# Optimization experiments

Measured on AMD Instinct MI355X. Metric: run time of the kernel, lower is better.

## Reference

```python
import jax, jax.numpy as jnp
from jax import lax
import numpy as np

D_MODEL = 1024
BATCH = 2
SEQ = 8192
DEPTH = 2
DEC_BATCH = 8
DEC_SEQ = 4096

GRID_W = 64
NA_HEAD_DIM = 32
NA_HEADS = D_MODEL // NA_HEAD_DIM
NA_ROWS = 8
NA_COLS = 16
NA_Q_COLS = 16
NA_K_COLS = NA_Q_COLS + NA_COLS
RWKV_HEAD_DIM = 64
RWKV_HEADS = D_MODEL // RWKV_HEAD_DIM
DECAY_LORA = 64
ICLR_LORA = 64
GATE_LORA = 160
GN_EPS = 64e-5
D_FF = 2816
N_EXPERTS = 8
TOP_K = 2
D_EXPERT = 3584
LN_EPS = 1e-5
N_EVEN = (DEPTH + 1) // 2
N_ODD = DEPTH // 2
ALPHA = (2 * DEPTH) ** 0.25
BETA = (8 * DEPTH) ** -0.25


def layer_norm(x, g, b):
    xf = x.astype(jnp.float32)
    xc = xf - jnp.mean(xf, axis=-1, keepdims=True)
    var = jnp.mean(xc * xc, axis=-1, keepdims=True)
    return (xc * lax.rsqrt(var + LN_EPS) * g.astype(jnp.float32) + b.astype(jnp.float32)).astype(x.dtype)


def _na_column_layout():
    n_cb = GRID_W // NA_Q_COLS
    q_cols = np.arange(GRID_W).reshape(n_cb, NA_Q_COLS)
    q_start = np.clip(q_cols - NA_COLS // 2, 0, GRID_W - NA_COLS)
    blk_start = np.clip(np.arange(n_cb) * NA_Q_COLS - NA_COLS // 2, 0, GRID_W - NA_K_COLS)
    key_cols = blk_start[:, None] + np.arange(NA_K_COLS)
    kc = key_cols[:, None, :]
    valid = (kc >= q_start[..., None]) & (kc < q_start[..., None] + NA_COLS)
    dc_idx = np.clip(kc - q_cols[..., None] + NA_COLS - 1, 0, 2 * NA_COLS - 2)
    return key_cols, valid, dc_idx


def neighbourhood_attention(x, w_qkv, rpb, w_o):
    b, l, d = x.shape
    rows = l // GRID_W
    kr = min(NA_ROWS, rows)
    n_cb = GRID_W // NA_Q_COLS
    key_cols, valid, dc_idx = _na_column_layout()
    qkv = jnp.einsum('bld,de->ble', x, w_qkv).reshape(b, rows, GRID_W, 3, NA_HEADS, NA_HEAD_DIM)
    q = qkv[:, :, :, 0] * (NA_HEAD_DIM ** -0.5)
    k = qkv[:, :, :, 1]
    v = qkv[:, :, :, 2]
    mask = np.broadcast_to(valid[:, :, None, :], (n_cb, NA_Q_COLS, kr, NA_K_COLS)).reshape(n_cb, NA_Q_COLS, kr * NA_K_COLS)

    def row_block(r):
        rs = jnp.clip(r - kr // 2, 0, rows - kr)
        q_r = lax.dynamic_index_in_dim(q, r, axis=1, keepdims=False).reshape(b, n_cb, NA_Q_COLS, NA_HEADS, NA_HEAD_DIM)

        def gather(t):
            t_r = lax.dynamic_slice_in_dim(t, rs, kr, axis=1)[:, :, key_cols]
            return jnp.moveaxis(t_r, 2, 1).reshape(b, n_cb, kr * NA_K_COLS, NA_HEADS, NA_HEAD_DIM)

        k_blk = gather(k)
        v_blk = gather(v)
        dr_idx = rs + jnp.arange(kr) - r + NA_ROWS - 1
        bias = rpb[:, dr_idx][:, :, dc_idx]
        bias = jnp.transpose(bias, (0, 2, 3, 1, 4)).reshape(NA_HEADS, n_cb, NA_Q_COLS, kr * NA_K_COLS)
        s = jnp.einsum('bcqhd,bckhd->bhcqk', q_r, k_blk).astype(jnp.float32) + bias.astype(jnp.float32)
        s = jnp.where(mask, s, -jnp.inf)
        p = jax.nn.softmax(s, axis=-1).astype(v.dtype)
        o = jnp.einsum('bhcqk,bckhd->bcqhd', p, v_blk)
        return o.reshape(b, GRID_W, d)

    out = lax.map(row_block, jnp.arange(rows))
    out = jnp.moveaxis(out, 0, 1).reshape(b, l, d)
    return jnp.einsum('bld,de->ble', out, w_o)


def _delta_rule_scan(r, w, k, v, a, bb, reverse):
    def step(S, inp):
        r_t, w_t, k_t, v_t, a_t, b_t = inp
        sa = jnp.einsum('bhvk,bhk->bhv', S, a_t)
        S = S * w_t[:, :, None, :] + sa[..., None] * b_t[:, :, None, :] + v_t[..., None] * k_t[:, :, None, :]
        return S, jnp.einsum('bhvk,bhk->bhv', S, r_t)
    s0 = jnp.zeros(r.shape[1:3] + (RWKV_HEAD_DIM, RWKV_HEAD_DIM), jnp.float32)
    _, y = lax.scan(step, s0, (r, w, k, v, a, bb), reverse=reverse)
    return jnp.moveaxis(y, 0, 1)


def rwkv7_bidirectional(x, mu, w_rkv, w0, w1, w2, a0, a1, a2, g1, g2, k_k, k_a, r_k, lnx_g, lnx_b, w_o):
    b, l, d = x.shape
    f32 = jnp.float32
    xp = jnp.pad(x, ((0, 0), (1, 1), (0, 0)))
    xx = 0.5 * (xp[:, :-2] + xp[:, 2:]) - x
    mix = lambda i: x + xx * mu[i]
    r, k, v = jnp.einsum('nbld,nde->nble', jnp.stack([mix(0), mix(2), mix(3)]), w_rkv)
    wl = w0[:, None, None, :] + jnp.einsum('zblr,zrd->zbld', jnp.tanh(jnp.einsum('bld,zdr->zblr', mix(1), w1)), w2)
    decay = jnp.exp(-jnp.exp(-jax.nn.softplus(-wl.astype(f32)) - 0.5))
    a = jax.nn.sigmoid((a0[:, None, None, :] + jnp.einsum('zblr,zrd->zbld', jnp.einsum('bld,zdr->zblr', mix(4), a1), a2)).astype(f32))
    g = jnp.einsum('blr,rd->bld', jax.nn.sigmoid(jnp.einsum('bld,dr->blr', mix(5), g1)), g2)
    heads = lambda t: t.reshape(t.shape[:-1] + (RWKV_HEADS, RWKV_HEAD_DIM))
    rf, kf, vf = heads(r.astype(f32)), heads(k.astype(f32)), heads(v.astype(f32))
    kk = heads(k.astype(f32) * k_k.astype(f32))
    kk = kk / jnp.maximum(jnp.sqrt(jnp.sum(kk * kk, axis=-1, keepdims=True)), 1e-12)
    a_h = heads(a)
    k_dir = kf[None] * (1.0 + (a_h - 1.0) * heads(k_a.astype(f32)))
    bb = kk[None] * a_h
    decay = heads(decay)
    tm = lambda t: jnp.moveaxis(t, 1, 0)
    r_t, v_t, na_t = tm(rf), tm(vf), tm(-kk)
    y_f = _delta_rule_scan(r_t, tm(decay[0]), tm(k_dir[0]), v_t, na_t, tm(bb[0]), reverse=False)
    y_b = _delta_rule_scan(r_t, tm(decay[1]), tm(k_dir[1]), v_t, na_t, tm(bb[1]), reverse=True)
    y = y_f + y_b
    yc = y - jnp.mean(y, axis=-1, keepdims=True)
    yn = (yc * lax.rsqrt(jnp.mean(yc * yc, axis=-1, keepdims=True) + GN_EPS)).reshape(b, l, d)
    yn = yn * lnx_g.astype(f32) + lnx_b.astype(f32)
    bonus = (jnp.sum(rf * (k_dir[0] + k_dir[1]) * r_k.astype(f32), axis=-1, keepdims=True) * vf).reshape(b, l, d)
    out = ((yn + bonus) * g.astype(f32)).astype(x.dtype)
    return jnp.einsum('bld,de->ble', out, w_o)


def swiglu(x, w_gate, w_up, w_down):
    h = jax.nn.silu(jnp.einsum('bld,df->blf', x, w_gate)) * jnp.einsum('bld,df->blf', x, w_up)
    return jnp.einsum('blf,fd->bld', h, w_down)


def moe_swiglu(x, w_router, b_router, w_gate, w_up, w_down):
    logits = jnp.einsum('bld,de->ble', x, w_router).astype(jnp.float32) + b_router.astype(jnp.float32)
    top_v, top_i = lax.top_k(logits, TOP_K)
    gates = jax.nn.softmax(top_v, axis=-1)
    combine = jnp.sum(jax.nn.one_hot(top_i, N_EXPERTS, dtype=jnp.float32) * gates[..., None], axis=-2).astype(x.dtype)
    out = jnp.zeros_like(x)
    for e in range(N_EXPERTS):
        out = out + combine[..., e:e + 1] * swiglu(x, w_gate[e], w_up[e], w_down[e])
    return out


def encoder_trunk(x, na_w_qkv, na_rpb, na_w_o, ffn_w_gate, ffn_w_up, ffn_w_down,
                  rwkv_mu, rwkv_w_rkv, rwkv_w0, rwkv_w1, rwkv_w2, rwkv_a0, rwkv_a1, rwkv_a2,
                  rwkv_g1, rwkv_g2, rwkv_k_k, rwkv_k_a, rwkv_r_k, rwkv_lnx_g, rwkv_lnx_b, rwkv_w_o,
                  moe_w_router, moe_b_router, moe_w_gate, moe_w_up, moe_w_down,
                  ln_mix_g, ln_mix_b, ln_ffn_g, ln_ffn_b):
    for i in range(DEPTH):
        j = i // 2
        if i % 2 == 0:
            h = neighbourhood_attention(x, na_w_qkv[j], na_rpb[j], na_w_o[j])
        else:
            h = rwkv7_bidirectional(x, rwkv_mu[j], rwkv_w_rkv[j], rwkv_w0[j], rwkv_w1[j], rwkv_w2[j],
                                    rwkv_a0[j], rwkv_a1[j], rwkv_a2[j], rwkv_g1[j], rwkv_g2[j],
                                    rwkv_k_k[j], rwkv_k_a[j], rwkv_r_k[j], rwkv_lnx_g[j], rwkv_lnx_b[j], rwkv_w_o[j])
        x = layer_norm(ALPHA * x + h, ln_mix_g[i], ln_mix_b[i])
        if i % 2 == 0:
            f = swiglu(x, ffn_w_gate[j], ffn_w_up[j], ffn_w_down[j])
        else:
            f = moe_swiglu(x, moe_w_router[j], moe_b_router[j], moe_w_gate[j], moe_w_up[j], moe_w_down[j])
        x = layer_norm(ALPHA * x + f, ln_ffn_g[i], ln_ffn_b[i])
    return x


def setup_inputs(seed: int = 0) -> dict:
    key = jax.random.key(seed)
    ks = iter(jax.random.split(key, 64))
    nrm = lambda shape, scale: jax.random.normal(next(ks), shape, jnp.float32) * scale
    D = D_MODEL
    s = D ** -0.5
    inp = {}
    inp['x_prompt'] = nrm((BATCH, SEQ, D), 1.0)
    inp['x_sample'] = nrm((DEC_BATCH, DEC_SEQ, D), 1.0)
    inp['na_w_qkv'] = jnp.concatenate([nrm((N_EVEN, D, D), s), nrm((N_EVEN, D, D), s), nrm((N_EVEN, D, D), s * BETA)], axis=-1)
    inp['na_rpb'] = nrm((N_EVEN, NA_HEADS, 2 * NA_ROWS - 1, 2 * NA_COLS - 1), 0.02)
    inp['na_w_o'] = nrm((N_EVEN, D, D), s * BETA)
    inp['ffn_w_gate'] = nrm((N_EVEN, D, D_FF), s * BETA)
    inp['ffn_w_up'] = nrm((N_EVEN, D, D_FF), s * BETA)
    inp['ffn_w_down'] = nrm((N_EVEN, D_FF, D), D_FF ** -0.5 * BETA)
    inp['rwkv_mu'] = jax.random.uniform(next(ks), (N_ODD, 6, D), jnp.float32)
    inp['rwkv_w_rkv'] = jnp.stack([nrm((N_ODD, D, D), s), nrm((N_ODD, D, D), s), nrm((N_ODD, D, D), s * BETA)], axis=1)
    inp['rwkv_w0'] = jnp.linspace(-6.0, -1.0, D, dtype=jnp.float32) + 0.5 + nrm((N_ODD, 2, D), 0.1)
    inp['rwkv_w1'] = nrm((N_ODD, 2, D, DECAY_LORA), s)
    inp['rwkv_w2'] = nrm((N_ODD, 2, DECAY_LORA, D), 0.1 * DECAY_LORA ** -0.5)
    inp['rwkv_a0'] = nrm((N_ODD, 2, D), 0.1)
    inp['rwkv_a1'] = nrm((N_ODD, 2, D, ICLR_LORA), s)
    inp['rwkv_a2'] = nrm((N_ODD, 2, ICLR_LORA, D), 0.1 * ICLR_LORA ** -0.5)
    inp['rwkv_g1'] = nrm((N_ODD, D, GATE_LORA), s)
    inp['rwkv_g2'] = nrm((N_ODD, GATE_LORA, D), GATE_LORA ** -0.5)
    inp['rwkv_k_k'] = 0.85 + nrm((N_ODD, D), 0.02)
    inp['rwkv_k_a'] = 1.0 + nrm((N_ODD, D), 0.02)
    inp['rwkv_r_k'] = nrm((N_ODD, RWKV_HEADS, RWKV_HEAD_DIM), 0.1)
    inp['rwkv_lnx_g'] = 1.0 + nrm((N_ODD, D), 0.02)
    inp['rwkv_lnx_b'] = nrm((N_ODD, D), 0.02)
    inp['rwkv_w_o'] = nrm((N_ODD, D, D), s * BETA)
    inp['moe_w_router'] = nrm((N_ODD, D, N_EXPERTS), s)
    inp['moe_b_router'] = nrm((N_ODD, N_EXPERTS), 0.01)
    inp['moe_w_gate'] = nrm((N_ODD, N_EXPERTS, D, D_EXPERT), s * BETA)
    inp['moe_w_up'] = nrm((N_ODD, N_EXPERTS, D, D_EXPERT), s * BETA)
    inp['moe_w_down'] = nrm((N_ODD, N_EXPERTS, D_EXPERT, D), D_EXPERT ** -0.5 * BETA)
    inp['ln_mix_g'] = 1.0 + nrm((DEPTH, D), 0.02)
    inp['ln_mix_b'] = nrm((DEPTH, D), 0.02)
    inp['ln_ffn_g'] = 1.0 + nrm((DEPTH, D), 0.02)
    inp['ln_ffn_b'] = nrm((DEPTH, D), 0.02)
    return inp
# ... rest of the reference not shown
```

## Files before the change

### kernel.hip

```cpp
#include <hip/hip_runtime.h>
#include <hip/hip_cooperative_groups.h>
#include <cstdio>
namespace cg = cooperative_groups;

#define LAS __attribute__((address_space(3)))
typedef unsigned short bf16_t;
typedef short bf16x8 __attribute__((ext_vector_type(8)));
typedef float f32x4 __attribute__((ext_vector_type(4)));
typedef float f32x16 __attribute__((ext_vector_type(16)));
typedef unsigned u32x4 __attribute__((ext_vector_type(4)));
typedef unsigned u32x2 __attribute__((ext_vector_type(2)));

constexpr int T = 49152, D = 1024;
constexpr float ALPHA = 1.41421356237309515f;
constexpr size_t SZ = (size_t)T * 1024 * 2;
constexpr size_t OFF_WRT = 0;
constexpr size_t OFF_W2T = OFF_WRT + 14680064;
constexpr size_t OFF_G2T = OFF_W2T + 524288;
constexpr size_t OFF_RWOT = OFF_G2T + 524288;
constexpr size_t OFF_CNT = OFF_RWOT + 2097152;
constexpr size_t OFF_TOKE = OFF_CNT + 256;
constexpr size_t OFF_TOKG = OFF_TOKE + 393216;
constexpr size_t OFF_TOKP = OFF_TOKG + 393216;
constexpr size_t OFF_ROWL = OFF_TOKP + 393216;
constexpr size_t OFF_ROWG = OFF_ROWL + 409600;
constexpr size_t OFF_BONUS = OFF_ROWG + 409600;
constexpr size_t OFF_BAR = OFF_BONUS + 6291456;
constexpr size_t BIG = 26214400;
constexpr size_t OFF_XB = BIG, OFF_QK = BIG + SZ, OFF_VT = BIG + 3 * SZ, OFF_O = BIG + 4 * SZ;
constexpr size_t OFF_WQKT = BIG + 5 * SZ, OFF_WVT = OFF_WQKT + 4194304, OFF_WOT = OFF_WVT + 2097152, OFF_WGUT = OFF_WOT + 2097152, OFF_WDT = OFF_WGUT + 11534336;
constexpr size_t OFF_EB = OFF_WDT + 5767168;
constexpr size_t OFF_H = BIG + SZ;
constexpr size_t OFF_XB2 = BIG, OFF_RKV = BIG + 2 * SZ, OFF_LBWA = BIG + 5 * SZ, OFF_LBG = OFF_LBWA + 25165824;
constexpr size_t OFF_YF = BIG, OFF_YB = BIG + SZ;
constexpr size_t OFF_WMGU = BIG, OFF_WMD = BIG + 117440512, OFF_XS = BIG + 176160768, OFF_XBM = OFF_XS + 209715200, OFF_HID = OFF_XBM;
constexpr size_t WS_NEED = OFF_HID + 183500800;
constexpr int MOE_CHUNK = 50;
constexpr size_t HID_BUF = (size_t)MOE_CHUNK * 256 * 7168;
constexpr int LDS_BYTES = 131072 + 512;

struct Params { const float* in[33]; float* X; unsigned char* ws; };
extern __shared__ __attribute__((aligned(16))) unsigned char shm[];
constexpr int LDS_TS = 131072, LDS_TAB = 131072 + 128;
__device__ __forceinline__ const float* INP(int i) {
  const LAS unsigned* tab = (const LAS unsigned*)((LAS unsigned char*)shm + LDS_TAB);
  const unsigned lo = __builtin_amdgcn_readfirstlane(tab[2 * i]), hi = __builtin_amdgcn_readfirstlane(tab[2 * i + 1]);
  return (const float*)(((unsigned long long)hi << 32) | lo);
}

__device__ __forceinline__ int tid_() { int t = threadIdx.x; asm volatile("" : "+v"(t)); return t; }
__device__ __forceinline__ unsigned cvt_pk_bf16(float lo, float hi) { unsigned r; asm("v_cvt_pk_bf16_f32 %0, %1, %2" : "=v"(r) : "v"(lo), "v"(hi)); return r; }
__device__ __forceinline__ bf16_t f2bf(float f) { return (bf16_t)(cvt_pk_bf16(f, 0.f) & 0xffffu); }
__device__ __forceinline__ float bflo(unsigned u) { return __uint_as_float(u << 16); }
__device__ __forceinline__ float bfhi(unsigned u) { return __uint_as_float(u & 0xffff0000u); }
__device__ __forceinline__ float wave_sum(float v) { for (int o = 32; o; o >>= 1) v += __shfl_xor(v, o); return v; }
template <int CTRL> __device__ __forceinline__ float dppf(float v) { return __builtin_bit_cast(float, __builtin_amdgcn_mov_dpp(__builtin_bit_cast(int, v), CTRL, 0xf, 0xf, true)); }
__device__ __forceinline__ float red4(float v) { v += dppf<0xB1>(v); v += dppf<0x4E>(v); return v; }
__device__ __forceinline__ float red8(float v) { v = red4(v); v += dppf<0x141>(v); return v; }
__device__ __forceinline__ float red16(float v) { v = red8(v); v += dppf<0x140>(v); return v; }
__device__ __forceinline__ float sigmoidf_(float x) { return __builtin_amdgcn_rcpf(1.f + __expf(-x)); }


#define XB_TMO      128
#define XB_XCNT(j)  (256  + 64 * (j))
#define XB_XSUB(j)  (1280 + 64 * (j))
#define XB_XGEN(j)  (2304 + 64 * (j))
#define XB_TOP      3328
#define XB_TOPGEN   3392
#define XCD_BAR_WORDS 3456
#define XB_SPIN_CAP (1u << 18)
__device__ __forceinline__ unsigned xb_ld(unsigned* p)              { return __hip_atomic_load(p, __ATOMIC_RELAXED, __HIP_MEMORY_SCOPE_AGENT); }
__device__ __forceinline__ unsigned xb_add(unsigned* p, unsigned v) { return __hip_atomic_fetch_add(p, v, __ATOMIC_RELAXED, __HIP_MEMORY_SCOPE_AGENT); }
__device__ __forceinline__ unsigned xb_xcc_id() { return (unsigned)__builtin_amdgcn_s_getreg((3 << 11) | 20) & 0xFu; }
#define XB_SPIN(cond, bar) do { unsigned _sp = 0; while (cond) { __builtin_amdgcn_s_sleep(1); \
    if ((++_sp & 255u) == 0u) { if (xb_ld(&(bar)[XB_TMO])) break; if (_sp > XB_SPIN_CAP) { atomicAdd(&(bar)[XB_TMO], 1u); break; } } } } while (0)
struct XcdBarrier { unsigned* bar; unsigned x; volatile LAS unsigned* st; };
__device__ __forceinline__ XcdBarrier xcd_barrier_post(unsigned* bar, volatile LAS unsigned* st) {
  XcdBarrier b; b.bar = bar; b.x = xb_xcc_id(); b.st = st;
  if (threadIdx.x == 0) (void)xb_add(&bar[XB_XCNT(b.x)], 1u);
  return b;
}
__device__ __forceinline__ void xcd_barrier_complete(unsigned* bar, unsigned x, unsigned& nloc, unsigned& nx) {
  const unsigned G = gridDim.x * gridDim.y * gridDim.z;
  unsigned sum, cnt, mine, sp = 0u;
  for (;;) {
    sum = 0u; cnt = 0u; mine = 0u;
#pragma unroll
    for (unsigned j = 0; j < 16; ++j) { const unsigned c = xb_ld(&bar[XB_XCNT(j)]); sum += c; cnt += (c > 0u) ? 1u : 0u; mine = (j == x) ? c : mine; }
    if (sum == G) break;
    __builtin_amdgcn_s_sleep(1);
    if ((++sp & 255u) == 0u) { if (xb_ld(&bar[XB_TMO])) break; if (sp > XB_SPIN_CAP) { atomicAdd(&bar[XB_TMO], 1u); break; } }
  }
  nloc = mine > 0u ? mine : 1u; nx = cnt > 0u ? cnt : 1u;
}
__device__ __forceinline__ void xcd_barrier(const XcdBarrier& b) {
  asm volatile("s_waitcnt vmcnt(0)" ::: "memory");
  __syncthreads();
  if (threadIdx.x == 0) {
    unsigned* bar = b.bar;
    __builtin_amdgcn_s_waitcnt(0);
    unsigned nloc = b.st[0], nx = b.st[1];
    if (nloc == 0u) { xcd_barrier_complete(bar, b.x, nloc, nx); b.st[0] = nloc; b.st[1] = nx; }
    const unsigned old = xb_add(&bar[XB_XSUB(b.x)], 1u);
    const unsigned gen = old / nloc;
    if (old + 1u == (gen + 1u) * nloc) {
      __builtin_amdgcn_fence(__ATOMIC_RELEASE, "agent");
      asm volatile("s_waitcnt vmcnt(0)" ::: "memory");
      const unsigned og = xb_add(&bar[XB_TOP], 1u);
      const unsigned tg = og / nx;
      if (og + 1u == (tg + 1u) * nx) xb_add(&bar[XB_TOPGEN], 1u);
      else XB_SPIN(xb_ld(&bar[XB_TOPGEN]) == tg, bar);
      __builtin_amdgcn_fence(__ATOMIC_ACQUIRE, "agent");
      xb_add(&bar[XB_XGEN(b.x)], 1u);
      asm volatile("s_waitcnt vmcnt(0)" ::: "memory");
    } else {
      XB_SPIN(xb_ld(&bar[XB_XGEN(b.x)]) == gen, bar);
      __builtin_amdgcn_fence(__ATOMIC_ACQUIRE, "agent");
      asm volatile("s_waitcnt vmcnt(0)" ::: "memory");
    }
  }
  __syncthreads();
}
// ... 320 lines not shown
}

__device__ __forceinline__ void ln_row2(const float* y0, const float* y1, const float* g, const float* b, int lane, f32x4 (&o0)[4], f32x4 (&o1)[4]) {
  f32x4 v[4], u[4]; float s0 = 0.f, s1 = 0.f;
#pragma unroll
  for (int k = 0; k < 4; ++k) { v[k] = *(const f32x4*)(y0 + k * 256 + lane * 4); u[k] = *(const f32x4*)(y1 + k * 256 + lane * 4); }
#pragma unroll
  for (int k = 0; k < 4; ++k) { s0 += v[k][0] + v[k][1] + v[k][2] + v[k][3]; s1 += u[k][0] + u[k][1] + u[k][2] + u[k][3]; }
  const float m0 = wave_sum(s0) * (1.f / 1024.f), m1 = wave_sum(s1) * (1.f / 1024.f); float q0 = 0.f, q1 = 0.f;
#pragma unroll
  for (int k = 0; k < 4; ++k) { v[k] = v[k] - m0; u[k] = u[k] - m1; q0 += v[k][0] * v[k][0] + v[k][1] * v[k][1] + v[k][2] * v[k][2] + v[k][3] * v[k][3]; q1 += u[k][0] * u[k][0] + u[k][1] * u[k][1] + u[k][2] * u[k][2] + u[k][3] * u[k][3]; }
  const float r0 = rsqrtf(wave_sum(q0) * (1.f / 1024.f) + 1e-5f), r1 = rsqrtf(wave_sum(q1) * (1.f / 1024.f) + 1e-5f);
#pragma unroll
  for (int k = 0; k < 4; ++k) { const f32x4 gg = *(const f32x4*)(g + k * 256 + lane * 4), bb = *(const f32x4*)(b + k * 256 + lane * 4); o0[k] = v[k] * r0 * gg + bb; o1[k] = u[k] * r1 * gg + bb; }
}

__device__ __forceinline__ void attn_phase(const bf16_t* __restrict__ QK, const bf16_t* __restrict__ VT, const float* __restrict__ EB, bf16_t* __restrict__ O) {
  const int tid = tid_(), lane = tid & 63, qi = lane & 15, g = lane >> 4;
  const int nw = gridDim.x * 8, w0 = blockIdx.x * 8 + (tid >> 6);
  const int krho = ((qi >> 2) * 8) + (qi & 3);
  int cur_combo = -1; f32x4 bias[8][2];
  for (int u = w0; u < 768 * 4 * 32; u += nw) {
    const int combo = u & 127, h = u & 31, c = (u >> 5) & 3, R = u >> 7;
    const float* eb = EB + (size_t)combo * (15 * 512) + lane * 8;
    if (combo != cur_combo) { cur_combo = combo;
#pragma unroll
      for (int i = 0; i < 8; ++i) { bias[i][0] = *(const f32x4*)(eb + (3 + i) * 512); bias[i][1] = *(const f32x4*)(eb + (3 + i) * 512 + 4); } }
    int seq_row0, rows; if (R < 256) { seq_row0 = R & ~127; rows = 128; } else { seq_row0 = 256 + ((R - 256) & ~63); rows = 64; }
    const int r = R - seq_row0; int rs = r - 4; rs = rs < 0 ? 0 : rs; rs = rs > rows - 8 ? rows - 8 : rs;
    const int blk = (c == 0) ? 0 : (c == 1) ? 8 : (c == 2) ? 24 : 32;
    const int qcol = 16 * c + qi;
    const bf16x8 qf = *(const bf16x8*)(QK + ((size_t)(R * 32 + h) * 64 + qcol) * 32 + g * 8);
    f32x4 s[8][2];
    const bf16_t* kbase = QK + (size_t)T * 1024 + ((size_t)((seq_row0 + rs) * 32 + h) * 64 + blk + krho) * 32 + g * 8;
#pragma unroll
    for (int i = 0; i < 8; ++i)
#pragma unroll
      for (int hh = 0; hh < 2; ++hh) {
        const bf16x8 kf = *(const bf16x8*)(kbase + (size_t)i * 65536 + hh * 128);
        s[i][hh] = __builtin_amdgcn_mfma_f32_16x16x32_bf16(kf, qf, (f32x4){0.f, 0.f, 0.f, 0.f}, 0, 0, 0);
      }
    if (rs - r == -4) {
#pragma unroll
      for (int i = 0; i < 8; ++i) { s[i][0] = s[i][0] + bias[i][0]; s[i][1] = s[i][1] + bias[i][1]; }
    } else {
      const float* ebr = eb + (rs - r + 7) * 512;
#pragma unroll
      for (int i = 0; i < 8; ++i) { s[i][0] = s[i][0] + *(const f32x4*)(ebr + i * 512); s[i][1] = s[i][1] + *(const f32x4*)(ebr + i * 512 + 4); }
    }
    float mx = -3.0e38f;
#pragma unroll
    for (int i = 0; i < 8; ++i)
#pragma unroll
      for (int hh = 0; hh < 2; ++hh) mx = fmaxf(fmaxf(mx, fmaxf(s[i][hh][0], s[i][hh][1])), fmaxf(s[i][hh][2], s[i][hh][3]));
    mx = fmaxf(mx, __shfl_xor(mx, 16)); mx = fmaxf(mx, __shfl_xor(mx, 32));
    float sum = 0.f;
#pragma unroll
    for (int i = 0; i < 8; ++i)
#pragma unroll
      for (int hh = 0; hh < 2; ++hh)
#pragma unroll
        for (int j = 0; j < 4; ++j) { const float e = __expf(s[i][hh][j] - mx); s[i][hh][j] = e; sum += e; }
    sum += __shfl_xor(sum, 16); sum += __shfl_xor(sum, 32);
    f32x4 o0 = {0.f, 0.f, 0.f, 0.f}, o1 = {0.f, 0.f, 0.f, 0.f};
#pragma unroll
    for (int i = 0; i < 8; ++i) {
      const u32x4 pu = pack8(s[i][0], s[i][1]); const bf16x8 pf = __builtin_bit_cast(bf16x8, pu);
      const bf16_t* vb = VT + (size_t)(seq_row0 + rs + i) * 65536 + (size_t)((h * 8 + (blk >> 3) + g) * 32 + qi) * 8;
      const bf16x8 v0 = *(const bf16x8*)vb, v1 = *(const bf16x8*)(vb + 16 * 8);
      o0 = __builtin_amdgcn_mfma_f32_16x16x32_bf16(v0, pf, o0, 0, 0, 0);
      o1 = __builtin_amdgcn_mfma_f32_16x16x32_bf16(v1, pf, o1, 0, 0, 0);
    }
    const float inv = 1.f / sum;
    bf16_t* op = O + (size_t)(R * 64 + qcol) * 1024 + h * 32 + g * 4;
    u32x2 a, b; a[0] = cvt_pk_bf16(o0[0] * inv, o0[1] * inv); a[1] = cvt_pk_bf16(o0[2] * inv, o0[3] * inv); b[0] = cvt_pk_bf16(o1[0] * inv, o1[1] * inv); b[1] = cvt_pk_bf16(o1[2] * inv, o1[3] * inv);
    *(u32x2*)op = a; *(u32x2*)(op + 16) = b;
  }
}

constexpr int SC_WD = 0, SC_AA = 2048, SC_KD = 4096, SC_BB = 6144, SC_NA = 8192, SC_RR = 10240, SC_VV = 12288, SC_YO = 14336;
typedef float f32x2 __attribute__((ext_vector_type(2)));
#define LO2(v) __builtin_shufflevector(v, v, 0, 1)
#define HI2(v) __builtin_shufflevector(v, v, 2, 3)
template <int NR, int z> __device__ __forceinline__ void scan_steps(LAS float* L, int wdo, int vrow, int ko, f32x2 (&St)[2][4]) {
  constexpr int sstep = z ? -64 : 64; const LAS float* bp = L + ko * 8 + (z ? 31 * 64 : 0);
  const LAS float* vp = L + SC_VV + vrow + (z ? 31 * 64 : 0); LAS float* yp = L + SC_YO + vrow + (z ? 31 * 64 : 0);
  f32x4 c[10]; float cv[NR];
  c[0] = *(const LAS f32x4*)(bp + SC_NA); c[1] = *(const LAS f32x4*)(bp + SC_NA + 4); c[2] = *(const LAS f32x4*)(bp + SC_WD + wdo); c[3] = *(const LAS f32x4*)(bp + SC_WD + wdo + 4);
  c[4] = *(const LAS f32x4*)(bp + SC_BB); c[5] = *(const LAS f32x4*)(bp + SC_BB + 4); c[6] = *(const LAS f32x4*)(bp + SC_KD); c[7] = *(const LAS f32x4*)(bp + SC_KD + 4);
  c[8] = *(const LAS f32x4*)(bp + SC_RR); c[9] = *(const LAS f32x4*)(bp + SC_RR + 4);
#pragma unroll
  for (int r = 0; r < NR; ++r) cv[r] = vp[r];
#pragma unroll 8
  for (int si = 0; si < 32; ++si) {
    f32x4 n[10]; float nv[NR];
    const LAS float* bn = bp + ((si < 31) ? sstep : 0); const LAS float* vn = vp + ((si < 31) ? sstep : 0);
    n[0] = *(const LAS f32x4*)(bn + SC_NA); n[1] = *(const LAS f32x4*)(bn + SC_NA + 4); n[2] = *(const LAS f32x4*)(bn + SC_WD + wdo); n[3] = *(const LAS f32x4*)(bn + SC_WD + wdo + 4);
    n[4] = *(const LAS f32x4*)(bn + SC_BB); n[5] = *(const LAS f32x4*)(bn + SC_BB + 4); n[6] = *(const LAS f32x4*)(bn + SC_KD); n[7] = *(const LAS f32x4*)(bn + SC_KD + 4);
    n[8] = *(const LAS f32x4*)(bn + SC_RR); n[9] = *(const LAS f32x4*)(bn + SC_RR + 4);
#pragma unroll
    for (int r = 0; r < NR; ++r) nv[r] = vn[r];
    float sa[NR], yy[NR];
#pragma unroll
    for (int r = 0; r < NR; ++r) { f32x2 p1 = St[r][0] * LO2(c[0]); p1 = St[r][1] * HI2(c[0]) + p1; p1 = St[r][2] * LO2(c[1]) + p1; p1 = St[r][3] * HI2(c[1]) + p1; sa[r] = p1[0] + p1[1]; }
#pragma unroll
    for (int r = 0; r < NR; ++r) sa[r] = red8(sa[r]);
#pragma unroll
    for (int r = 0; r < NR; ++r) { const f32x2 s2 = {sa[r], sa[r]}, v2 = {cv[r], cv[r]};
      St[r][0] = St[r][0] * LO2(c[2]) + (s2 * LO2(c[4]) + v2 * LO2(c[6])); St[r][1] = St[r][1] * HI2(c[2]) + (s2 * HI2(c[4]) + v2 * HI2(c[6]));
      St[r][2] = St[r][2] * LO2(c[3]) + (s2 * LO2(c[5]) + v2 * LO2(c[7])); St[r][3] = St[r][3] * HI2(c[3]) + (s2 * HI2(c[5]) + v2 * HI2(c[7])); }
#pragma unroll
    for (int r = 0; r < NR; ++r) { f32x2 q1 = St[r][0] * LO2(c[8]); q1 = St[r][1] * HI2(c[8]) + q1; q1 = St[r][2] * LO2(c[9]) + q1; q1 = St[r][3] * HI2(c[9]) + q1; yy[r] = q1[0] + q1[1]; }
#pragma unroll
    for (int r = 0; r < NR; ++r) yy[r] = red8(yy[r]);
#pragma unroll
    for (int r = 0; r < NR; ++r) yp[r] = yy[r];
#pragma unroll
    for (int j = 0; j < 10; ++j) c[j] = n[j];
#pragma unroll
    for (int r = 0; r < NR; ++r) cv[r] = nv[r];
    bp = bn; vp = vn; yp += sstep;
  }
}
__device__ __forceinline__ int chain_chunks(int chain) { return chain < 0 ? 0 : (chain < 64 ? 256 : 128); }
__device__ __forceinline__ void scan_block(unsigned char* ws, LAS float* Lall, int chainA, int modeA, int rbA, int chainB, int modeB, int rbB) {
  const int tid = tid_(), wid = tid >> 6, lane = tid & 63, grp = wid >> 2, gw4 = wid & 3, gtid = tid & 255;
  const int chain = grp ? chainB : chainA, mode = grp ? modeB : modeA, rowbase = grp ? rbB : rbA;
  LAS float* L = Lall + grp * 16384;
  const bool helper = (mode == 2), helped = (grp == 0) && (modeB == 2);
  const int nA = chain_chunks(chainA), nB = chain_chunks(chainB), nloop = nA > nB ? nA : nB;
  const int cc = chain < 0 ? 0 : chain;
  int h, z, Lq; size_t tok0;
  if (cc < 64) { h = (cc & 31) >> 1; z = cc & 1; Lq = 8192; tok0 = (size_t)(cc >> 5) * 8192; }
  else { const int c2 = cc - 64; h = (c2 & 31) >> 1; z = c2 & 1; Lq = 4096; tok0 = 16384 + (size_t)(c2 >> 5) * 4096; }
  const int nchunk = chain < 0 ? 0 : Lq / 32;
  const bf16_t* RKV = (const bf16_t*)(ws + OFF_RKV); const bf16_t* LBWA = (const bf16_t*)(ws + OFF_LBWA); const bf16_t* W2T = (const bf16_t*)(ws + OFF_W2T);
  bf16_t* Y = (bf16_t*)(ws + (z ? OFF_YB : OFF_YF)); float* bonus = (float*)(ws + OFF_BONUS);
  const int tk = gtid >> 3, c8 = (gtid & 7) * 8, ch0 = h * 64 + c8;
  const int ko = lane & 7, vl = lane >> 3, vrow = mode ? rowbase + gw4 * 8 + vl : gw4 * 16 + vl * 2;
  const int mat = gw4 >> 1, ntile = gw4 & 1;
  const f32x4 kk0 = *(const f32x4*)(INP(18) + ch0), kk1 = *(const f32x4*)(INP(18) + ch0 + 4), ka0 = *(const f32x4*)(INP(19) + ch0), ka1 = *(const f32x4*)(INP(19) + ch0 + 4);
  const f32x4 rk0 = *(const f32x4*)(INP(20) + ch0), rk1 = *(const f32x4*)(INP(20) + ch0 + 4);
  bf16x8 bfrag[4]; const int chb = h * 64 + ntile * 32 + (lane & 31);
#pragma unroll
  for (int ks = 0; ks < 4; ++ks) bfrag[ks] = *(const bf16x8*)(W2T + ((size_t)(mat * 2 + z) * 1024 + chb) * 64 + ks * 16 + (lane >> 5) * 8);
  const float bias0 = (mat ? INP(13) : INP(10))[z * 1024 + chb];
  u32x4 rawr, rawk, rawv; bf16x8 afrag[4];
  { const size_t tb = tok0 + (size_t)(z ? (nchunk > 0 ? nchunk - 1 : 0) : 0) * 32; const bf16_t* rp = RKV + (tb + tk) * 3072 + ch0;
    rawr = *(const u32x4*)rp; rawk = *(const u32x4*)(rp + 1024); rawv = *(const u32x4*)(rp + 2048);
#pragma unroll
    for (int ks = 0; ks < 4; ++ks) afrag[ks] = *(const bf16x8*)(LBWA + (tb + (lane & 31)) * 256 + mat * 128 + z * 64 + ks * 16 + (lane >> 5) * 8); }
  f32x2 St[2][4];
#pragma unroll
  for (int r = 0; r < 2; ++r)
#pragma unroll
    for (int j = 0; j < 4; ++j) St[r][j] = (f32x2){0.f, 0.f};
#define LORA_TILE(BASE) do { f32x16 acc; \
      _Pragma("unroll") for (int j = 0; j < 16; ++j) acc[j] = 0.f; \
      _Pragma("unroll") for (int ks = 0; ks < 4; ++ks) acc = __builtin_amdgcn_mfma_f32_32x32x16_bf16(afrag[ks], bfrag[ks], acc, 0, 0, 0); \
      LAS float* dst = (BASE) + (mat ? SC_AA : SC_WD) + ntile * 32 + (lane & 31); \
      _Pragma("unroll") for (int rg = 0; rg < 16; ++rg) { const int row = (rg & 3) + 8 * (rg >> 2) + 4 * (lane >> 5); const float sg = sigmoidf_(acc[rg] + bias0); \
        dst[row * 64] = mat ? sg : __expf(-0.60653065971263342f * sg); } } while (0)
  if (helper && nchunk > 0) { LORA_TILE(Lall); }
  for (int ci = 0; ci < nloop; ++ci) {
    const bool act = ci < nchunk; const int wdo = helped ? ((ci & 1) ? 16384 : 0) : 0;
    const size_t tb = tok0 + (size_t)(act ? (z ? nchunk - 1 - ci : ci) : 0) * 32;
    if (act && !helped && !helper) { LORA_TILE(L); }
    __syncthreads();
    if (act && !helper) {
      float r8[8], k8[8], kx[8]; float ss = 0.f;
#pragma unroll
      for (int j = 0; j < 4; ++j) { r8[2 * j] = bflo(rawr[j]); r8[2 * j + 1] = bfhi(rawr[j]); k8[2 * j] = bflo(rawk[j]); k8[2 * j + 1] = bfhi(rawk[j]); }
#pragma unroll
      for (int j = 0; j < 8; ++j) { kx[j] = k8[j] * (j < 4 ? kk0[j & 3] : kk1[j & 3]); ss += kx[j] * kx[j]; }
      ss = red8(ss); const float inv = __builtin_amdgcn_rsqf(fmaxf(ss, 1e-24f));
      const f32x4 a0 = *(const LAS f32x4*)(L + wdo + SC_AA + tk * 64 + c8), a1 = *(const LAS f32x4*)(L + wdo + SC_AA + tk * 64 + c8 + 4);
      f32x4 kd[2], bb[2], na[2], rr[2], vv[2]; float bon = 0.f;
#pragma unroll
      for (int j = 0; j < 8; ++j) { const float a = (j < 4 ? a0[j & 3] : a1[j & 3]), kav = (j < 4 ? ka0[j & 3] : ka1[j & 3]), rkv = (j < 4 ? rk0[j & 3] : rk1[j & 3]);
        const float kn = kx[j] * inv, kdv = k8[j] * (1.f + (a - 1.f) * kav); kd[j >> 2][j & 3] = kdv; bb[j >> 2][j & 3] = kn * a; na[j >> 2][j & 3] = -kn; rr[j >> 2][j & 3] = r8[j]; bon += r8[j] * kdv * rkv; }
#pragma unroll
      for (int j = 0; j < 4; ++j) { vv[j >> 1][(j & 1) * 2] = bflo(rawv[j]); vv[j >> 1][(j & 1) * 2 + 1] = bfhi(rawv[j]); }
      LAS float* lp = L + tk * 64 + c8;
      *(LAS f32x4*)(lp + SC_KD) = kd[0]; *(LAS f32x4*)(lp + SC_KD + 4) = kd[1]; *(LAS f32x4*)(lp + SC_BB) = bb[0]; *(LAS f32x4*)(lp + SC_BB + 4) = bb[1];
      *(LAS f32x4*)(lp + SC_NA) = na[0]; *(LAS f32x4*)(lp + SC_NA + 4) = na[1]; *(LAS f32x4*)(lp + SC_RR) = rr[0]; *(LAS f32x4*)(lp + SC_RR + 4) = rr[1];
      *(LAS f32x4*)(lp + SC_VV) = vv[0]; *(LAS f32x4*)(lp + SC_VV + 4) = vv[1];
      bon = red8(bon); if ((gtid & 7) == 0 && rowbase == 0) bonus[((tb + tk) * 16 + h) * 2 + z] = bon;
    }
    __syncthreads();
    if (act && ci + 1 < nchunk) { const size_t tn = tok0 + (size_t)(z ? nchunk - 2 - ci : ci + 1) * 32; const bf16_t* rp = RKV + (tn + tk) * 3072 + ch0;
      if (!helper) { rawr = *(const u32x4*)rp; rawk = *(const u32x4*)(rp + 1024); rawv = *(const u32x4*)(rp + 2048); }
#pragma unroll
      for (int ks = 0; ks < 4; ++ks) afrag[ks] = *(const bf16x8*)(LBWA + (tn + (lane & 31)) * 256 + mat * 128 + z * 64 + ks * 16 + (lane >> 5) * 8);
      if (helper) { LORA_TILE(Lall + (((ci + 1) & 1) ? 16384 : 0)); } }
    if (act && !helper) { if (mode) { if (z) scan_steps<1, 1>(L, wdo, vrow, ko, St); else scan_steps<1, 0>(L, wdo, vrow, ko, St); } else { if (z) scan_steps<2, 1>(L, wdo, vrow, ko, St); else scan_steps<2, 0>(L, wdo, vrow, ko, St); } }
    __syncthreads();
    if (act && !helper) {
      if (mode) { const int c4 = rowbase + (gtid & 7) * 4; const f32x4 yv = *(const LAS f32x4*)(L + SC_YO + tk * 64 + c4); u32x2 o; o[0] = cvt_pk_bf16(yv[0], yv[1]); o[1] = cvt_pk_bf16(yv[2], yv[3]);
        *(u32x2*)(Y + (tb + tk) * 1024 + h * 64 + c4) = o; }
      else { const f32x4 y0 = *(const LAS f32x4*)(L + SC_YO + tk * 64 + c8), y1 = *(const LAS f32x4*)(L + SC_YO + tk * 64 + c8 + 4);
        *(u32x4*)(Y + (tb + tk) * 1024 + ch0) = pack8(y0, y1); }
    }
  }
  __syncthreads();
#undef LORA_TILE
}

__global__ void __launch_bounds__(512, 2) mega(Params p) {
  cg::grid_group grid = cg::this_grid();
  LAS unsigned char* lds = (LAS unsigned char*)shm;
  LAS int* TS = (LAS int*)(lds + LDS_TS);
  unsigned char* ws = p.ws;
  { const unsigned* ka = (const unsigned*)__builtin_amdgcn_kernarg_segment_ptr(); if (threadIdx.x < 66) ((LAS unsigned*)(lds + LDS_TAB))[threadIdx.x] = ka[threadIdx.x]; }
  __syncthreads();
  const int G = gridDim.x, nw = G * 8;
  const long ngt = (long)G * 512;
#define PH_VARS const int tid = tid_(), lane = tid & 63, wid = tid >> 6, gw = blockIdx.x * 8 + wid; const long gt = (long)blockIdx.x * 512 + tid; (void)lane; (void)gw; (void)gt;
  float* X = p.X;

  { PH_VARS
  {
    int rot = 0; float* tile = (float*)shm;
    const float* wqkv = INP(2);
    rot = cvt_run(mkjob(wqkv, 3072, 1024, 1024, (bf16_t*)(ws + OFF_WQKT), 1024, 0, 0, nullptr, 0.17677669529663687f, 0), tile, rot);
    rot = cvt_run(mkjob(wqkv + 1024, 3072, 1024, 1024, (bf16_t*)(ws + OFF_WQKT), 1024, 1024, 0, nullptr, 1.f, 0), tile, rot);
    rot = cvt_run(mkjob(wqkv + 2048, 3072, 1024, 1024, (bf16_t*)(ws + OFF_WVT), 1024, 0, 0, nullptr, 1.f, 0), tile, rot);
    rot = cvt_run(mkjob(INP(4), 1024, 1024, 1024, (bf16_t*)(ws + OFF_WOT), 1024, 0, 0, nullptr, 1.f, 0), tile, rot);
    rot = cvt_run(mkjob(INP(5), 2816, 1024, 2816, (bf16_t*)(ws + OFF_WGUT), 1024, 0, 0, nullptr, 1.f, 1), tile, rot);
    rot = cvt_run(mkjob(INP(6), 2816, 1024, 2816, (bf16_t*)(ws + OFF_WGUT), 1024, 128, 0, nullptr, 1.f, 1), tile, rot);
    rot = cvt_run(mkjob(INP(7), 1024, 2816, 1024, (bf16_t*)(ws + OFF_WDT), 2816, 0, 0, nullptr, 1.f, 0), tile, rot);
    bf16_t* wrt = (bf16_t*)(ws + OFF_WRT); const float* mu = INP(8);
    for (int half = 0; half < 2; ++half) {
      const int c0 = half * 1024;
      rot = cvt_run(mkjob(INP(9), 1024, 1024, 1024, wrt, 2048, 0, c0, half ? mu + 0 * 1024 : nullptr, 1.f, 0), tile, rot);
      rot = cvt_run(mkjob(INP(9) + 1048576, 1024, 1024, 1024, wrt, 2048, 1024, c0, half ? mu + 2 * 1024 : nullptr, 1.f, 0), tile, rot);
      rot = cvt_run(mkjob(INP(9) + 2097152, 1024, 1024, 1024, wrt, 2048, 2048, c0, half ? mu + 3 * 1024 : nullptr, 1.f, 0), tile, rot);
      rot = cvt_run(mkjob(INP(11), 64, 1024, 64, wrt, 2048, 3072, c0, half ? mu + 1 * 1024 : nullptr, 1.f, 0), tile, rot);
      rot = cvt_run(mkjob(INP(11) + 65536, 64, 1024, 64, wrt, 2048, 3136, c0, half ? mu + 1 * 1024 : nullptr, 1.f, 0), tile, rot);
      rot = cvt_run(mkjob(INP(14), 64, 1024, 64, wrt, 2048, 3200, c0, half ? mu + 4 * 1024 : nullptr, 1.f, 0), tile, rot);
      rot = cvt_run(mkjob(INP(14) + 65536, 64, 1024, 64, wrt, 2048, 3264, c0, half ? mu + 4 * 1024 : nullptr, 1.f, 0), tile, rot);
      rot = cvt_run(mkjob(INP(16), 160, 1024, 160, wrt, 2048, 3328, c0, half ? mu + 5 * 1024 : nullptr, 1.f, 0), tile, rot);
    }
    rot = cvt_run(mkjob(nullptr, 0, 2048, 96, wrt, 2048, 3488, 0, nullptr, 1.f, 0), tile, rot);
    bf16_t* w2t = (bf16_t*)(ws + OFF_W2T);
    rot = cvt_run(mkjob(INP(12), 1024, 64, 1024, w2t, 64, 0, 0, nullptr, 1.f, 0), tile, rot);
    rot = cvt_run(mkjob(INP(12) + 65536, 1024, 64, 1024, w2t, 64, 1024, 0, nullptr, 1.f, 0), tile, rot);
    rot = cvt_run(mkjob(INP(15), 1024, 64, 1024, w2t, 64, 2048, 0, nullptr, 1.f, 0), tile, rot);
    rot = cvt_run(mkjob(INP(15) + 65536, 1024, 64, 1024, w2t, 64, 3072, 0, nullptr, 1.f, 0), tile, rot);
    rot = cvt_run(mkjob(INP(17), 1024, 160, 1024, (bf16_t*)(ws + OFF_G2T), 256, 0, 0, nullptr, 1.f, 0), tile, rot);
    rot = cvt_run(mkjob(nullptr, 0, 96, 1024, (bf16_t*)(ws + OFF_G2T), 256, 0, 160, nullptr, 1.f, 0), tile, rot);
    rot = cvt_run(mkjob(INP(23), 1024, 1024, 1024, (bf16_t*)(ws + OFF_RWOT), 1024, 0, 0, nullptr, 1.f, 0), tile, rot);
    bf16_t* xb = (bf16_t*)(ws + OFF_XB);
    { const float* x0 = INP(0); const float* x1 = INP(1);
    for (long i0 = gt; i0 < (long)T * 256; i0 += 4 * ngt) { f32x4 v[4];
#pragma unroll
      for (int u = 0; u < 4; ++u) { const long i = i0 + u * ngt; if (i < (long)T * 256) v[u] = (i < 16384L * 256) ? *(const f32x4*)(x0 + i * 4) : *(const f32x4*)(x1 + (i - 16384L * 256) * 4); }
#pragma unroll
      for (int u = 0; u < 4; ++u) { const long i = i0 + u * ngt; if (i < (long)T * 256) { *(f32x4*)(X + i * 4) = v[u]; u32x2 o; o[0] = cvt_pk_bf16(v[u][0], v[u][1]); o[1] = cvt_pk_bf16(v[u][2], v[u][3]); *(u32x2*)(xb + i * 4) = o; } } } }
    { float* EBt = (float*)(ws + OFF_EB); const float* rpb = INP(3);
      for (long i = gt; i < 128L * 15 * 512; i += ngt) { const int e = (int)(i & 7), ln = (int)((i >> 3) & 63), dr = (int)((i >> 9) % 15), combo = (int)((i >> 9) / 15);
        const int h = combo & 31, c = combo >> 5, qi = ln & 15, g = ln >> 4; const int blk = (c == 0) ? 0 : (c == 1) ? 8 : (c == 2) ? 24 : 32;
        const int kcol = blk + g * 8 + e, qcol = 16 * c + qi; int qstart = qcol - 8; qstart = qstart < 0 ? 0 : qstart; qstart = qstart > 48 ? 48 : qstart;
        const bool valid = (kcol >= qstart) && (kcol < qstart + 16); int dc = kcol - qcol + 15; dc = dc < 0 ? 0 : dc; dc = dc > 30 ? 30 : dc;
        EBt[i] = valid ? rpb[(h * 15 + dr) * 31 + dc] : -3.0e38f; } }
    int* cnt = (int*)(ws + OFF_CNT); int* rowl = (int*)(ws + OFF_ROWL);
    if (gt < 16) cnt[gt] = 0;
    if (blockIdx.x == 0) for (int i = tid; i < XCD_BAR_WORDS; i += 512) ((unsigned*)(ws + OFF_BAR))[i] = 0u;
    if (tid < 2) ((LAS unsigned*)(lds + LDS_TS + 80))[tid] = 0u;
    for (long i = gt; i < 102400; i += ngt) rowl[i] = -1;
  }
  }
  grid.sync();
  __syncthreads();
  const XcdBarrier xb = xcd_barrier_post((unsigned*)(ws + OFF_BAR), (volatile LAS unsigned*)(lds + LDS_TS + 80));
  { PH_VARS
  { Gemm g{(const bf16_t*)(ws + OFF_XB), (const bf16_t*)(ws + OFF_WQKT), 1024}; StaticOrder S; S.init(T, 2048); EpiQK2 E{(bf16_t*)(ws + OFF_QK)}; gemm_phase(lds, g, S, E); }
  { Gemm g{(const bf16_t*)(ws + OFF_WVT), (const bf16_t*)(ws + OFF_XB), 1024}; StaticOrder S; S.init(1024, T); EpiVT E{(bf16_t*)(ws + OFF_VT)}; gemm_phase(lds, g, S, E); }
  }
// ... 196 lines not shown
```

Before: 7.425 ms.

## Rescale RWKV scan state by chunk cumulative decay to drop per-step decay multiply

Reformulates the chunked RWKV-7 recurrence so the per-step state update no longer multiplies by the decay vector. The decays are turned into cumulative products inside the LoRA tile epilogue, and k, b, a and r are pre-scaled by the cumulative decay or its reciprocal. A single rescale by the chunk's total decay is applied at the end of each chunk. This removes one LDS vector load pair and one multiply per step in the serial scan, and adds more epilogue work, reciprocals that may lose precision when cumulative decays get very small, and 1 KB of extra LDS.

```diff
diff --git a/kernel.hip b/kernel.hip
--- a/kernel.hip
+++ b/kernel.hip
@@ -37,7 +37,7 @@
 constexpr size_t WS_NEED = OFF_HID + 183500800;
 constexpr int MOE_CHUNK = 50;
 constexpr size_t HID_BUF = (size_t)MOE_CHUNK * 256 * 7168;
-constexpr int LDS_BYTES = 131072 + 512;
+constexpr int LDS_BYTES = 131072 + 512 + 1024;
 
 struct Params { const float* in[33]; float* X; unsigned char* ws; };
 extern __shared__ __attribute__((aligned(16))) unsigned char shm[];
@@ -524,22 +524,20 @@
 typedef float f32x2 __attribute__((ext_vector_type(2)));
 #define LO2(v) __builtin_shufflevector(v, v, 0, 1)
 #define HI2(v) __builtin_shufflevector(v, v, 2, 3)
-template <int NR, int z> __device__ __forceinline__ void scan_steps(LAS float* L, int wdo, int vrow, int ko, f32x2 (&St)[2][4]) {
+template <int NR, int z> __device__ __forceinline__ void scan_steps(LAS float* L, const LAS float* GT, int vrow, int ko, f32x2 (&St)[2][4]) {
   constexpr int sstep = z ? -64 : 64; const LAS float* bp = L + ko * 8 + (z ? 31 * 64 : 0);
   const LAS float* vp = L + SC_VV + vrow + (z ? 31 * 64 : 0); LAS float* yp = L + SC_YO + vrow + (z ? 31 * 64 : 0);
-  f32x4 c[10]; float cv[NR];
-  c[0] = *(const LAS f32x4*)(bp + SC_NA); c[1] = *(const LAS f32x4*)(bp + SC_NA + 4); c[2] = *(const LAS f32x4*)(bp + SC_WD + wdo); c[3] = *(const LAS f32x4*)(bp + SC_WD + wdo + 4);
-  c[4] = *(const LAS f32x4*)(bp + SC_BB); c[5] = *(const LAS f32x4*)(bp + SC_BB + 4); c[6] = *(const LAS f32x4*)(bp + SC_KD); c[7] = *(const LAS f32x4*)(bp + SC_KD + 4);
-  c[8] = *(const LAS f32x4*)(bp + SC_RR); c[9] = *(const LAS f32x4*)(bp + SC_RR + 4);
+  f32x4 c[8]; float cv[NR];
+  c[0] = *(const LAS f32x4*)(bp + SC_NA); c[1] = *(const LAS f32x4*)(bp + SC_NA + 4); c[2] = *(const LAS f32x4*)(bp + SC_BB); c[3] = *(const LAS f32x4*)(bp + SC_BB + 4);
+  c[4] = *(const LAS f32x4*)(bp + SC_KD); c[5] = *(const LAS f32x4*)(bp + SC_KD + 4); c[6] = *(const LAS f32x4*)(bp + SC_RR); c[7] = *(const LAS f32x4*)(bp + SC_RR + 4);
 #pragma unroll
   for (int r = 0; r < NR; ++r) cv[r] = vp[r];
 #pragma unroll 8
   for (int si = 0; si < 32; ++si) {
-    f32x4 n[10]; float nv[NR];
+    f32x4 n[8]; float nv[NR];
     const LAS float* bn = bp + ((si < 31) ? sstep : 0); const LAS float* vn = vp + ((si < 31) ? sstep : 0);
-    n[0] = *(const LAS f32x4*)(bn + SC_NA); n[1] = *(const LAS f32x4*)(bn + SC_NA + 4); n[2] = *(const LAS f32x4*)(bn + SC_WD + wdo); n[3] = *(const LAS f32x4*)(bn + SC_WD + wdo + 4);
-    n[4] = *(const LAS f32x4*)(bn + SC_BB); n[5] = *(const LAS f32x4*)(bn + SC_BB + 4); n[6] = *(const LAS f32x4*)(bn + SC_KD); n[7] = *(const LAS f32x4*)(bn + SC_KD + 4);
-    n[8] = *(const LAS f32x4*)(bn + SC_RR); n[9] = *(const LAS f32x4*)(bn + SC_RR + 4);
+    n[0] = *(const LAS f32x4*)(bn + SC_NA); n[1] = *(const LAS f32x4*)(bn + SC_NA + 4); n[2] = *(const LAS f32x4*)(bn + SC_BB); n[3] = *(const LAS f32x4*)(bn + SC_BB + 4);
+    n[4] = *(const LAS f32x4*)(bn + SC_KD); n[5] = *(const LAS f32x4*)(bn + SC_KD + 4); n[6] = *(const LAS f32x4*)(bn + SC_RR); n[7] = *(const LAS f32x4*)(bn + SC_RR + 4);
 #pragma unroll
     for (int r = 0; r < NR; ++r) nv[r] = vn[r];
     float sa[NR], yy[NR];
@@ -549,26 +547,30 @@
     for (int r = 0; r < NR; ++r) sa[r] = red8(sa[r]);
 #pragma unroll
     for (int r = 0; r < NR; ++r) { const f32x2 s2 = {sa[r], sa[r]}, v2 = {cv[r], cv[r]};
-      St[r][0] = St[r][0] * LO2(c[2]) + (s2 * LO2(c[4]) + v2 * LO2(c[6])); St[r][1] = St[r][1] * HI2(c[2]) + (s2 * HI2(c[4]) + v2 * HI2(c[6]));
-      St[r][2] = St[r][2] * LO2(c[3]) + (s2 * LO2(c[5]) + v2 * LO2(c[7])); St[r][3] = St[r][3] * HI2(c[3]) + (s2 * HI2(c[5]) + v2 * HI2(c[7])); }
-#pragma unroll
-    for (int r = 0; r < NR; ++r) { f32x2 q1 = St[r][0] * LO2(c[8]); q1 = St[r][1] * HI2(c[8]) + q1; q1 = St[r][2] * LO2(c[9]) + q1; q1 = St[r][3] * HI2(c[9]) + q1; yy[r] = q1[0] + q1[1]; }
+      St[r][0] = s2 * LO2(c[2]) + (v2 * LO2(c[4]) + St[r][0]); St[r][1] = s2 * HI2(c[2]) + (v2 * HI2(c[4]) + St[r][1]);
+      St[r][2] = s2 * LO2(c[3]) + (v2 * LO2(c[5]) + St[r][2]); St[r][3] = s2 * HI2(c[3]) + (v2 * HI2(c[5]) + St[r][3]); }
+#pragma unroll
+    for (int r = 0; r < NR; ++r) { f32x2 q1 = St[r][0] * LO2(c[6]); q1 = St[r][1] * HI2(c[6]) + q1; q1 = St[r][2] * LO2(c[7]) + q1; q1 = St[r][3] * HI2(c[7]) + q1; yy[r] = q1[0] + q1[1]; }
 #pragma unroll
     for (int r = 0; r < NR; ++r) yy[r] = red8(yy[r]);
 #pragma unroll
     for (int r = 0; r < NR; ++r) yp[r] = yy[r];
 #pragma unroll
-    for (int j = 0; j < 10; ++j) c[j] = n[j];
+    for (int j = 0; j < 8; ++j) c[j] = n[j];
 #pragma unroll
     for (int r = 0; r < NR; ++r) cv[r] = nv[r];
     bp = bn; vp = vn; yp += sstep;
   }
+  { const f32x4 t0 = *(const LAS f32x4*)(GT + ko * 8), t1 = *(const LAS f32x4*)(GT + ko * 8 + 4);
+#pragma unroll
+    for (int r = 0; r < NR; ++r) { St[r][0] = St[r][0] * LO2(t0); St[r][1] = St[r][1] * HI2(t0); St[r][2] = St[r][2] * LO2(t1); St[r][3] = St[r][3] * HI2(t1); } }
 }
 __device__ __forceinline__ int chain_chunks(int chain) { return chain < 0 ? 0 : (chain < 64 ? 256 : 128); }
 __device__ __forceinline__ void scan_block(unsigned char* ws, LAS float* Lall, int chainA, int modeA, int rbA, int chainB, int modeB, int rbB) {
   const int tid = tid_(), wid = tid >> 6, lane = tid & 63, grp = wid >> 2, gw4 = wid & 3, gtid = tid & 255;
   const int chain = grp ? chainB : chainA, mode = grp ? modeB : modeA, rowbase = grp ? rbB : rbA;
   LAS float* L = Lall + grp * 16384;
+  LAS float* GTB = (LAS float*)((LAS unsigned char*)Lall + 131072 + 512);
   const bool helper = (mode == 2), helped = (grp == 0) && (modeB == 2);
   const int nA = chain_chunks(chainA), nB = chain_chunks(chainB), nloop = nA > nB ? nA : nB;
   const int cc = chain < 0 ? 0 : chain;
@@ -597,17 +599,29 @@
   for (int r = 0; r < 2; ++r)
 #pragma unroll
     for (int j = 0; j < 4; ++j) St[r][j] = (f32x2){0.f, 0.f};
-#define LORA_TILE(BASE) do { f32x16 acc; \
+#define LORA_TILE(BASE, GTP) do { f32x16 acc; \
       _Pragma("unroll") for (int j = 0; j < 16; ++j) acc[j] = 0.f; \
       _Pragma("unroll") for (int ks = 0; ks < 4; ++ks) acc = __builtin_amdgcn_mfma_f32_32x32x16_bf16(afrag[ks], bfrag[ks], acc, 0, 0, 0); \
-      LAS float* dst = (BASE) + (mat ? SC_AA : SC_WD) + ntile * 32 + (lane & 31); \
-      _Pragma("unroll") for (int rg = 0; rg < 16; ++rg) { const int row = (rg & 3) + 8 * (rg >> 2) + 4 * (lane >> 5); const float sg = sigmoidf_(acc[rg] + bias0); \
-        dst[row * 64] = mat ? sg : __expf(-0.60653065971263342f * sg); } } while (0)
-  if (helper && nchunk > 0) { LORA_TILE(Lall); }
+      const int half_ = lane >> 5; \
+      if (mat) { LAS float* dst = (BASE) + SC_AA + ntile * 32 + (lane & 31); \
+        _Pragma("unroll") for (int rg = 0; rg < 16; ++rg) { const int row = (rg & 3) + 8 * (rg >> 2) + 4 * half_; dst[row * 64] = sigmoidf_(acc[rg] + bias0); } } \
+      else { float w_[16], G_[4], O_[4], E_[4];   \
+        _Pragma("unroll") for (int rg = 0; rg < 16; ++rg) w_[rg] = __expf(-0.60653065971263342f * sigmoidf_(acc[rg] + bias0)); \
+        if (!z) { _Pragma("unroll") for (int m = 0; m < 4; ++m) { w_[4 * m + 1] *= w_[4 * m]; w_[4 * m + 2] *= w_[4 * m + 1]; w_[4 * m + 3] *= w_[4 * m + 2]; G_[m] = w_[4 * m + 3]; } } \
+        else    { _Pragma("unroll") for (int m = 0; m < 4; ++m) { w_[4 * m + 2] *= w_[4 * m + 3]; w_[4 * m + 1] *= w_[4 * m + 2]; w_[4 * m] *= w_[4 * m + 1]; G_[m] = w_[4 * m]; } } \
+        _Pragma("unroll") for (int m = 0; m < 4; ++m) O_[m] = __shfl_xor(G_[m], 32); \
+        float R_ = 1.f; \
+        if (!z) { _Pragma("unroll") for (int m = 0; m < 4; ++m) { E_[m] = half_ ? R_ * O_[m] : R_; R_ *= G_[m] * O_[m]; } } \
+        else    { _Pragma("unroll") for (int m = 3; m >= 0; --m) { E_[m] = half_ ? R_ : R_ * O_[m]; R_ *= G_[m] * O_[m]; } } \
+        LAS float* dst = (BASE) + SC_WD + ntile * 32 + (lane & 31); \
+        _Pragma("unroll") for (int rg = 0; rg < 16; ++rg) { const int row = (rg & 3) + 8 * (rg >> 2) + 4 * half_; dst[row * 64] = w_[rg] * E_[rg >> 2]; } \
+        if (half_ == 0) (GTP)[ntile * 32 + (lane & 31)] = R_; } } while (0)
+  if (helper && nchunk > 0) { LORA_TILE(Lall, GTB); }
   for (int ci = 0; ci < nloop; ++ci) {
     const bool act = ci < nchunk; const int wdo = helped ? ((ci & 1) ? 16384 : 0) : 0;
     const size_t tb = tok0 + (size_t)(act ? (z ? nchunk - 1 - ci : ci) : 0) * 32;
-    if (act && !helped && !helper) { LORA_TILE(L); }
+    LAS float* GT = GTB + (grp * 2 + (helped ? (ci & 1) : 0)) * 64;
+    if (act && !helped && !helper) { LORA_TILE(L, GT); }
     __syncthreads();
     if (act && !helper) {
       float r8[8], k8[8], kx[8]; float ss = 0.f;
@@ -623,6 +637,14 @@
         const float kn = kx[j] * inv, kdv = k8[j] * (1.f + (a - 1.f) * kav); kd[j >> 2][j & 3] = kdv; bb[j >> 2][j & 3] = kn * a; na[j >> 2][j & 3] = -kn; rr[j >> 2][j & 3] = r8[j]; bon += r8[j] * kdv * rkv; }
 #pragma unroll
       for (int j = 0; j < 4; ++j) { vv[j >> 1][(j & 1) * 2] = bflo(rawv[j]); vv[j >> 1][(j & 1) * 2 + 1] = bfhi(rawv[j]); }
+      { const LAS float* gp = L + wdo + SC_WD + c8; const int tkp = z ? tk + 1 : tk - 1; const bool hv = (tkp >= 0) && (tkp < 32); const int tkc = hv ? tkp : tk;
+        const f32x4 g0 = *(const LAS f32x4*)(gp + tk * 64), g1 = *(const LAS f32x4*)(gp + tk * 64 + 4);
+        f32x4 p0 = *(const LAS f32x4*)(gp + tkc * 64), p1 = *(const LAS f32x4*)(gp + tkc * 64 + 4);
+        if (!hv) { p0 = (f32x4){1.f, 1.f, 1.f, 1.f}; p1 = p0; }
+        f32x4 i0, i1;
+#pragma unroll
+        for (int j = 0; j < 4; ++j) { i0[j] = __builtin_amdgcn_rcpf(g0[j]); i1[j] = __builtin_amdgcn_rcpf(g1[j]); }
+        kd[0] = kd[0] * i0; kd[1] = kd[1] * i1; bb[0] = bb[0] * i0; bb[1] = bb[1] * i1; na[0] = na[0] * p0; na[1] = na[1] * p1; rr[0] = rr[0] * g0; rr[1] = rr[1] * g1; }
       LAS float* lp = L + tk * 64 + c8;
       *(LAS f32x4*)(lp + SC_KD) = kd[0]; *(LAS f32x4*)(lp + SC_KD + 4) = kd[1]; *(LAS f32x4*)(lp + SC_BB) = bb[0]; *(LAS f32x4*)(lp + SC_BB + 4) = bb[1];
       *(LAS f32x4*)(lp + SC_NA) = na[0]; *(LAS f32x4*)(lp + SC_NA + 4) = na[1]; *(LAS f32x4*)(lp + SC_RR) = rr[0]; *(LAS f32x4*)(lp + SC_RR + 4) = rr[1];
@@ -634,8 +656,8 @@
       if (!helper) { rawr = *(const u32x4*)rp; rawk = *(const u32x4*)(rp + 1024); rawv = *(const u32x4*)(rp + 2048); }
 #pragma unroll
       for (int ks = 0; ks < 4; ++ks) afrag[ks] = *(const bf16x8*)(LBWA + (tn + (lane & 31)) * 256 + mat * 128 + z * 64 + ks * 16 + (lane >> 5) * 8);
-      if (helper) { LORA_TILE(Lall + (((ci + 1) & 1) ? 16384 : 0)); } }
-    if (act && !helper) { if (mode) { if (z) scan_steps<1, 1>(L, wdo, vrow, ko, St); else scan_steps<1, 0>(L, wdo, vrow, ko, St); } else { if (z) scan_steps<2, 1>(L, wdo, vrow, ko, St); else scan_steps<2, 0>(L, wdo, vrow, ko, St); } }
+      if (helper) { LORA_TILE(Lall + (((ci + 1) & 1) ? 16384 : 0), GTB + ((ci + 1) & 1) * 64); } }
+    if (act && !helper) { if (mode) { if (z) scan_steps<1, 1>(L, GT, vrow, ko, St); else scan_steps<1, 0>(L, GT, vrow, ko, St); } else { if (z) scan_steps<2, 1>(L, GT, vrow, ko, St); else scan_steps<2, 0>(L, GT, vrow, ko, St); } }
     __syncthreads();
     if (act && !helper) {
       if (mode) { const int c4 = rowbase + (gtid & 7) * 4; const f32x4 yv = *(const LAS f32x4*)(L + SC_YO + tk * 64 + c4); u32x2 o; o[0] = cvt_pk_bf16(yv[0], yv[1]); o[1] = cvt_pk_bf16(yv[2], yv[3]);
```

Measured after the change: 7.303 ms. Within noise of the previous version (-1.6%).
